# Optimization experiments

Measured on AMD Instinct MI355X. Metric: run time of the kernel, lower is better.

The kernel has to match this reference:

```python
import jax
import jax.numpy as jnp
from jax import lax
import numpy as np

D_MODEL = 1024
BATCH = 16
SEQ = 256
DEPTH = 2
DEC_BATCH = 2
DEC_SEQ = 4096
PAST_LEN = 512

GRID_W = 64
Q_BLOCK = 128
ROPE_THETA = 10000.0
EPS = 1e-6

GQA_HEADS = 8
GQA_KV_HEADS = 2
GQA_REP = GQA_HEADS // GQA_KV_HEADS
GQA_HEAD_DIM = 64
GQA_WIDTH = GQA_HEADS * GQA_HEAD_DIM
GQA_KV_WIDTH = GQA_KV_HEADS * GQA_HEAD_DIM
GLA_HEADS = 4
GLA_DK = 64
GLA_DV = 128
GLA_WIDTH = GLA_HEADS * GLA_DV
GLA_K_WIDTH = GLA_HEADS * GLA_DK
GLA_RANK = 16
GLA_NORMALIZER = 16.0
GLA_CHUNK = 64
MLA_HEADS = 4
MLA_Q_LORA = 256
MLA_KV_LORA = 256
MLA_NOPE_DIM = 64
MLA_ROPE_DIM = 32
MLA_V_DIM = 128
MLA_WIDTH = MLA_HEADS * MLA_V_DIM

IN_SPLITS = (GQA_WIDTH, GQA_KV_WIDTH, GQA_KV_WIDTH, GQA_WIDTH,
             GLA_K_WIDTH, GLA_K_WIDTH, GLA_WIDTH, GLA_WIDTH, GLA_RANK, GLA_RANK,
             MLA_Q_LORA, MLA_KV_LORA, MLA_ROPE_DIM, MLA_WIDTH,
             D_MODEL, D_MODEL, D_MODEL)
N_IN = sum(IN_SPLITS)


def rms_norm(x, g):
    xf = x.astype(jnp.float32)
    y = xf * lax.rsqrt(jnp.mean(xf * xf, axis=-1, keepdims=True) + EPS)
    return (y * g.astype(jnp.float32)).astype(x.dtype)


def rope_1d(x, pos):
    half = x.shape[-1] // 2
    freqs = ROPE_THETA ** (-jnp.arange(half, dtype=jnp.float32) / half)
    ang = pos[:, None] * freqs
    ang = ang.reshape((1, ang.shape[0]) + (1,) * (x.ndim - 3) + (half,))
    cos, sin = jnp.cos(ang), jnp.sin(ang)
    xf = x.astype(jnp.float32)
    x1, x2 = xf[..., :half], xf[..., half:]
    return jnp.concatenate([x1 * cos - x2 * sin, x1 * sin + x2 * cos], axis=-1).astype(x.dtype)


def axial_rope(x, row, col):
    h = x.shape[-1] // 2
    return jnp.concatenate([rope_1d(x[..., :h], row), rope_1d(x[..., h:], col)], axis=-1)


def block_attention(q, k, v):
    b, nq, g, r, dq = q.shape
    dv = v.shape[-1]
    scale = dq ** -0.5
    qb = q.reshape(b, nq // Q_BLOCK, Q_BLOCK, g, r, dq).swapaxes(0, 1)

    def one_block(qi):
        s = jnp.einsum('bqgrd,bkgd->bgrqk', qi, k).astype(jnp.float32) * scale
        p = jax.nn.softmax(s, axis=-1).astype(v.dtype)
        return jnp.einsum('bgrqk,bkgv->bqgrv', p, v)

    o = lax.map(one_block, qb)
    return o.swapaxes(0, 1).reshape(b, nq, g * r, dv)


def gla_chunked(q, k, v, log_a, s0):
    b, n, h, dk = q.shape
    dv = v.shape[-1]
    nc = n // GLA_CHUNK

    def chunks(t):
        return t.astype(jnp.float32).reshape((b, nc, GLA_CHUNK) + t.shape[2:]).swapaxes(0, 1)

    mask = jnp.tril(jnp.ones((GLA_CHUNK, GLA_CHUNK), dtype=bool))[None, :, :, None, None]

    def step(s, inp):
        qc, kc, vc, gc = inp
        cum = jnp.cumsum(gc, axis=1)
        last = cum[:, -1]
        o_inter = jnp.einsum('bchk,bhkv->bchv', qc * jnp.exp(cum), s)
        decay = jnp.exp(jnp.where(mask, cum[:, :, None] - cum[:, None, :], -jnp.inf))
        att = jnp.einsum('bihk,bjhk,bijhk->bhij', qc, kc, decay)
        o_intra = jnp.einsum('bhij,bjhv->bihv', att, vc)
        s_new = jnp.exp(last)[..., None] * s + jnp.einsum(
            'bjhk,bjhv->bhkv', kc * jnp.exp(last[:, None] - cum), vc)
        return s_new, o_inter + o_intra

    s_fin, o = lax.scan(step, s0.astype(jnp.float32), (chunks(q), chunks(k), chunks(v), chunks(log_a)))
    return o.swapaxes(0, 1).reshape(b, n, h, dv), s_fin


def gla_bidirectional(q, k, v, la_f, la_b, s0_f, s0_b):
    flip = lambda t: jnp.flip(t, axis=1)
    o_f, s_f = gla_chunked(q, k, v, la_f, s0_f)
    o_b, s_b = gla_chunked(flip(q), flip(k), flip(v), flip(la_b), s0_b)
    return o_f + flip(o_b), s_f, s_b


def modulation(cond, w, b):
    m = (jax.nn.silu(cond) @ w + b)[..., None, :]
    return jnp.split(m, 3, axis=-1)


def mixer(h, p, pos, cache):
    bsz, n, _ = h.shape
    z = h @ p['w_in']
    offs = [int(i) for i in np.cumsum(IN_SPLITS)[:-1]]
    (qa, ka, va, ga, qg, kg, vg, gg, rf, rb,
     qlat, kvlat, kr, gc, m1, m2, m3) = jnp.split(z, offs, axis=-1)
    is_ctx = cache is None

    qa = rms_norm(qa.reshape(bsz, n, GQA_KV_HEADS, GQA_REP, GQA_HEAD_DIM), p['g_q_norm'])
    ka = rms_norm(ka.reshape(bsz, n, GQA_KV_HEADS, GQA_HEAD_DIM), p['g_k_norm'])
    va = va.reshape(bsz, n, GQA_KV_HEADS, GQA_HEAD_DIM)
    if is_ctx:
        k_all, v_all = ka, va
    else:
        row, col = pos
        qa = axial_rope(qa, row, col)
        k_all = jnp.concatenate([cache['gqa_k'].astype(h.dtype), axial_rope(ka, row, col)], axis=1)
        v_all = jnp.concatenate([cache['gqa_v'].astype(h.dtype), va], axis=1)
    y_a = block_attention(qa, k_all, v_all).reshape(bsz, n, GQA_WIDTH)
    y_a = (y_a * jax.nn.silu(ga)) @ p['w_o_gqa']

    qg = qg.reshape(bsz, n, GLA_HEADS, GLA_DK) * (GLA_DK ** -0.5)
    kg = kg.reshape(bsz, n, GLA_HEADS, GLA_DK)
    vg = vg.reshape(bsz, n, GLA_HEADS, GLA_DV)
    la_f = jax.nn.log_sigmoid((rf @ p['w_gla_decay_fwd'] + p['b_gla_decay_fwd']).astype(jnp.float32))
    la_b = jax.nn.log_sigmoid((rb @ p['w_gla_decay_bwd'] + p['b_gla_decay_bwd']).astype(jnp.float32))
    la_f = la_f.reshape(bsz, n, GLA_HEADS, GLA_DK) / GLA_NORMALIZER
    la_b = la_b.reshape(bsz, n, GLA_HEADS, GLA_DK) / GLA_NORMALIZER
    if is_ctx:
        s0_f = jnp.zeros((bsz, GLA_HEADS, GLA_DK, GLA_DV), jnp.float32)
        s0_b = s0_f
    else:
        s0_f, s0_b = cache['gla_fwd'], cache['gla_bwd']
    o_g, s_f, s_b = gla_bidirectional(qg, kg, vg, la_f, la_b, s0_f, s0_b)
    o_g = rms_norm(o_g.astype(h.dtype), p['g_gla_out']).reshape(bsz, n, GLA_WIDTH)
    y_b = (o_g * jax.nn.silu(gg)) @ p['w_o_gla']

    cq = (rms_norm(qlat, p['g_mla_q']) @ p['w_mla_uq']).reshape(bsz, n, MLA_HEADS, MLA_NOPE_DIM + MLA_ROPE_DIM)
    q_nope, q_rope = cq[..., :MLA_NOPE_DIM], cq[..., MLA_NOPE_DIM:]
    ckv = rms_norm(kvlat, p['g_mla_kv'])
    if is_ctx:
        ckv_all, kr_all = ckv, kr
    else:
        q_rope = axial_rope(q_rope, row, col)
        kr_lat = axial_rope(kr[:, :, None, :], row, col)[:, :, 0]
        ckv_all = jnp.concatenate([cache['mla_ckv'].astype(h.dtype), ckv], axis=1)
        kr_all = jnp.concatenate([cache['mla_krope'].astype(h.dtype), kr_lat], axis=1)
    nk = ckv_all.shape[1]
    kv = (ckv_all @ p['w_mla_ukv']).reshape(bsz, nk, MLA_HEADS, MLA_NOPE_DIM + MLA_V_DIM)
    k_nope, v_c = kv[..., :MLA_NOPE_DIM], kv[..., MLA_NOPE_DIM:]
    k_c = jnp.concatenate(
        [k_nope, jnp.broadcast_to(kr_all[:, :, None, :], (bsz, nk, MLA_HEADS, MLA_ROPE_DIM))], axis=-1)
    q_c = jnp.concatenate([q_nope, q_rope], axis=-1)[:, :, :, None, :]
    y_c = block_attention(q_c, k_c, v_c).reshape(bsz, n, MLA_WIDTH)
    y_c = (y_c * jax.nn.silu(gc)) @ p['w_o_mla']

    merged = jax.nn.sigmoid(m1) * y_a + jax.nn.sigmoid(m2) * y_b + jax.nn.sigmoid(m3) * y_c
    out = merged @ p['w_out']
    ctx_tensors = (ka, va, ckv, kr, s_f, s_b) if is_ctx else None
    return out, ctx_tensors


def setup_inputs(seed: int = 0) -> dict:
    key = jax.random.key(seed)
    keys = iter(jax.random.split(key, 40))
    L, D = DEPTH, D_MODEL

    def nrm(shape, scale):
        return jax.random.normal(next(keys), shape, jnp.float32) * scale

    return {
        'x_prompt': nrm((BATCH, SEQ, D), 1.0),
        'x_sample': nrm((DEC_BATCH, DEC_SEQ, D), 1.0),
        'cache_gqa_k': nrm((DEC_BATCH, DEPTH, PAST_LEN, GQA_KV_HEADS, GQA_HEAD_DIM), 1.0),
        'cache_gqa_v': nrm((DEC_BATCH, DEPTH, PAST_LEN, GQA_KV_HEADS, GQA_HEAD_DIM), 1.0),
        'cache_mla_ckv': nrm((DEC_BATCH, DEPTH, PAST_LEN, MLA_KV_LORA), 1.0),
        'cache_mla_krope': nrm((DEC_BATCH, DEPTH, PAST_LEN, MLA_ROPE_DIM), 1.0),
        'state_gla_fwd': nrm((DEC_BATCH, DEPTH, GLA_HEADS, GLA_DK, GLA_DV), 0.5),
        'state_gla_bwd': nrm((DEC_BATCH, DEPTH, GLA_HEADS, GLA_DK, GLA_DV), 0.5),
        'c': nrm((DEC_BATCH, D), 1.0),
        'c_ctx': nrm((D,), 1.0),
        'w_mod': nrm((L, D, 3 * D), 0.5 * D ** -0.5),
        'b_mod': nrm((L, 3 * D), 0.02),
        'g_pre': 1.0 + nrm((L, D), 0.02),
        'g_post': 1.0 + nrm((L, D), 0.02),
        'w_in': nrm((L, D, N_IN), D ** -0.5),
        'g_q_norm': 1.0 + nrm((L, GQA_HEAD_DIM), 0.02),
        'g_k_norm': 1.0 + nrm((L, GQA_HEAD_DIM), 0.02),
        'w_gla_decay_fwd': nrm((L, GLA_RANK, GLA_K_WIDTH), GLA_RANK ** -0.5),
        'b_gla_decay_fwd': nrm((L, GLA_K_WIDTH), 0.1),
        'w_gla_decay_bwd': nrm((L, GLA_RANK, GLA_K_WIDTH), GLA_RANK ** -0.5),
        'b_gla_decay_bwd': nrm((L, GLA_K_WIDTH), 0.1),
        'g_gla_out': 1.0 + nrm((L, GLA_DV), 0.02),
        'g_mla_q': 1.0 + nrm((L, MLA_Q_LORA), 0.02),
        'g_mla_kv': 1.0 + nrm((L, MLA_KV_LORA), 0.02),
        'w_mla_uq': nrm((L, MLA_Q_LORA, MLA_HEADS * (MLA_NOPE_DIM + MLA_ROPE_DIM)), MLA_Q_LORA ** -0.5),
        'w_mla_ukv': nrm((L, MLA_KV_LORA, MLA_HEADS * (MLA_NOPE_DIM + MLA_V_DIM)), MLA_KV_LORA ** -0.5),
        'w_o_gqa': nrm((L, GQA_WIDTH, D), GQA_WIDTH ** -0.5),
        'w_o_gla': nrm((L, GLA_WIDTH, D), GLA_WIDTH ** -0.5),
        'w_o_mla': nrm((L, MLA_WIDTH, D), MLA_WIDTH ** -0.5),
        'w_out': nrm((L, D, D), D ** -0.5),
    }

# ... rest of the reference not shown
```

## Files before the change

kernel.hip:

```cpp
#include <hip/hip_runtime.h>
#include <hip/hip_cooperative_groups.h>
#include <cstdio>
namespace cg = cooperative_groups;

typedef unsigned short bfr;
typedef __attribute__((ext_vector_type(8))) short bf16x8;
typedef __attribute__((ext_vector_type(4))) float f32x4;
typedef __attribute__((ext_vector_type(4))) unsigned u32x4;
typedef __attribute__((ext_vector_type(2))) unsigned u32x2;

#define NROWS 12288
#define NCTX 4096
#define ZLD 6976
#define LDT 72
#define SMEM_SHORTS (4 * 128 * LDT)

#define C_QA 0
#define C_KA 512
#define C_VA 640
#define C_GA 768
#define C_QG 1280
#define C_KG 1536
#define C_VG 1792
#define C_GG 2304
// ... 222 lines not shown
                                         f32x4 (&acc)[4][NQ], bfr* sm) {
  constexpr int QI = NQ / 2;
  constexpr int STG = 4096 + QI * 2048;
  const int tid = TIDX, lane = tid & 63, wid = tid >> 6;
  const int wr = wid >> 1, wc = wid & 1;
  const int l15 = lane & 15, g = lane >> 4;
  const bfr* pp[2];
  const bfr* qp[QI];
  {
    const int r0 = tid >> 2;
    const int c = (tid & 3) ^ (((tid >> 5) & 1) * 3);
#pragma unroll
    for (int i = 0; i < 2; i++) pp[i] = P + (long)(r0 + 64 * i) * ldp + c * 8;
#pragma unroll
    for (int i = 0; i < QI; i++) qp[i] = Q + (long)(r0 + 64 * i) * ldq + c * 8;
  }
  const int nk = K >> 5;
  auto issue = [&](int T) {
    bfr* nb_ = sm + (T & 3) * STG;
    glds16(pp[0] + T * 32, nb_ + tid * 8);
    glds16(pp[1] + T * 32, nb_ + 2048 + tid * 8);
#pragma unroll
    for (int i = 0; i < QI; i++) glds16(qp[i] + T * 32, nb_ + 4096 + i * 2048 + tid * 8);
  };
  issue(0);
  issue(1);
  issue(2);
  const int pos = (g ^ (((l15 >> 3) & 1) * 3)) * 8;
  for (int kt = 0; kt < nk; kt++) {
    if (kt + 2 < nk) {
      if (QI == 2) asm volatile("s_waitcnt vmcnt(8)" ::: "memory"); else asm volatile("s_waitcnt vmcnt(6)" ::: "memory");
    } else if (kt + 1 < nk) {
      if (QI == 2) asm volatile("s_waitcnt vmcnt(4)" ::: "memory"); else asm volatile("s_waitcnt vmcnt(3)" ::: "memory");
    } else {
      asm volatile("s_waitcnt vmcnt(0)" ::: "memory");
    }
    __builtin_amdgcn_s_barrier();
    if (kt + 3 < nk) issue(kt + 3);
    const bfr* Ps = sm + (kt & 3) * STG;
    const bfr* Qs = Ps + 4096;
    bf16x8 pf[4], qf[NQ];
#pragma unroll
    for (int m = 0; m < 4; m++) pf[m] = *(const bf16x8*)(Ps + (wr * 64 + m * 16 + l15) * 32 + pos);
#pragma unroll
    for (int n = 0; n < NQ; n++) qf[n] = *(const bf16x8*)(Qs + (wc * 16 * NQ + n * 16 + l15) * 32 + pos);
#pragma unroll
    for (int m = 0; m < 4; m++)
#pragma unroll
      for (int n = 0; n < NQ; n++) acc[m][n] = mfma16(pf[m], qf[n], acc[m][n]);
  }
  __syncthreads();
}

__device__ __forceinline__ void gemm256x128(const bfr* __restrict__ P, long ldp, int pmax,
                                            const bfr* __restrict__ Q, long ldq, int K,
                                            f32x4 (&acc)[8][4], bfr* sm, int mode = 0) {
  const int tid = TIDX, lane = tid & 63, wid = tid >> 6;
  const int wr = wid >> 1, wc = wid & 1;
  const int l15 = lane & 15, g = lane >> 4;
  const bfr* pp[4];
  const bfr* qp[2];
  {
    const int r0 = tid >> 2;
    const int c = (tid & 3) ^ (((tid >> 5) & 1) * 3);
#pragma unroll
    for (int i = 0; i < 4; i++) pp[i] = P + (long)min(r0 + 64 * i, pmax - 1) * ldp + c * 8;
#pragma unroll
    for (int i = 0; i < 2; i++) qp[i] = Q + (long)(r0 + 64 * i) * ldq + c * 8;
  }
  const int nk = K >> 5;
#define GEMMW_ISSUE(T)                                                   \
  do {                                                                   \
    bfr* nb_ = sm + ((T) % 3) * 12288;                                   \
    glds16(pp[0] + (T) * 32, nb_ + tid * 8);                             \
    glds16(pp[1] + (T) * 32, nb_ + 2048 + tid * 8);                      \
    glds16(pp[2] + (T) * 32, nb_ + 4096 + tid * 8);                      \
    glds16(pp[3] + (T) * 32, nb_ + 6144 + tid * 8);                      \
    glds16(qp[0] + (T) * 32, nb_ + 8192 + tid * 8);                      \
    glds16(qp[1] + (T) * 32, nb_ + 10240 + tid * 8);                     \
  } while (0)
  GEMMW_ISSUE(0);
  GEMMW_ISSUE(1);
  const int pos = (g ^ (((l15 >> 3) & 1) * 3)) * 8;
  int st = 0;
  for (int kt = 0; kt < nk; kt++) {
    if (kt + 1 < nk) asm volatile("s_waitcnt vmcnt(6)" ::: "memory");
    else asm volatile("s_waitcnt vmcnt(0)" ::: "memory");
    __builtin_amdgcn_s_barrier();
    if (kt + 2 < nk && mode != 1) GEMMW_ISSUE(kt + 2);
    const bfr* Ps = sm + st * 12288;
    const bfr* Qs = Ps + 8192;
    st = (st == 2) ? 0 : st + 1;
    bf16x8 qf[4], pf[8];
#pragma unroll
    for (int n = 0; n < 4; n++) qf[n] = *(const bf16x8*)(Qs + (wc * 64 + n * 16 + l15) * 32 + pos);
#pragma unroll
    for (int m = 0; m < 8; m++) pf[m] = *(const bf16x8*)(Ps + (wr * 128 + m * 16 + l15) * 32 + pos);
#pragma unroll
    for (int m = 0; m < 8; m++)
#pragma unroll
      for (int n = 0; n < 4; n++) acc[m][n] = mfma16(pf[m], qf[n], acc[m][n]);
    __builtin_amdgcn_sched_group_barrier(0x100, 6, 0);
#pragma unroll
    for (int i = 0; i < 6; i++) {
      __builtin_amdgcn_sched_group_barrier(0x008, 4, 0);
      __builtin_amdgcn_sched_group_barrier(0x100, 1, 0);
    }
    __builtin_amdgcn_sched_group_barrier(0x008, 8, 0);
  }
#undef GEMMW_ISSUE
  __syncthreads();
}

__device__ __forceinline__ void phase_s0(const Params& p, bfr* sm) {
  const int tid = TIDX;
  float* rope = (float*)(p.ws + WS_ROPE);
  for (int idx = blockIdx.x * 256 + tid; idx < 1536; idx += gridDim.x * 256) {
    if (idx < 1024) {
      int pos = idx >> 4, i = idx & 15;
      float fr = powf(10000.f, -(float)i / 16.f);
      float a = (float)pos * fr;
      rope[idx] = cosf(a);
      rope[1024 + idx] = sinf(a);
    } else {
      int j = idx - 1024;
      int pos = j >> 3, i = j & 7;
      float fr = powf(10000.f, -(float)i / 8.f);
      float a = (float)pos * fr;
      rope[2048 + j] = cosf(a);
      rope[2560 + j] = sinf(a);
    }
  }
  float* smf = (float*)sm;
  float* modp = (float*)(p.ws + WS_MODP);
  for (int it = blockIdx.x; it < 768; it += gridDim.x) {
    int l = it / 384, rem = it % 384, cgp = rem >> 3, ks = rem & 7;
    int col = cgp * 64 + (tid & 63), kq = tid >> 6;
    const float* w = p.in[10] + (long)l * 1024 * 3072 + col;
    float a0 = 0.f, a1 = 0.f, a2 = 0.f;
    int k0 = ks * 128 + kq * 32;
#pragma unroll 8
    for (int k = k0; k < k0 + 32; k++) {
      float wv = w[(long)k * 3072];
      a0 += siluf(p.in[9][k]) * wv;
      a1 += siluf(p.in[8][k]) * wv;
      a2 += siluf(p.in[8][1024 + k]) * wv;
    }
    smf[(kq * 3 + 0) * 64 + (tid & 63)] = a0;
    smf[(kq * 3 + 1) * 64 + (tid & 63)] = a1;
    smf[(kq * 3 + 2) * 64 + (tid & 63)] = a2;
    __syncthreads();
    if (tid < 192) {
      int c = tid >> 6, cc = tid & 63;
      float s = smf[(0 * 3 + c) * 64 + cc] + smf[(1 * 3 + c) * 64 + cc] + smf[(2 * 3 + c) * 64 + cc] + smf[(3 * 3 + c) * 64 + cc];
      modp[((ks * 2 + l) * 3 + c) * 3072 + cgp * 64 + cc] = s;
    }
    __syncthreads();
  }
}

__device__ __forceinline__ void phase_s1(const Params& p) {
  float* modp = (float*)(p.ws + WS_MODP);
  float* mod = (float*)(p.ws + WS_MOD);
// ... 62 lines not shown
__device__ __forceinline__ void phase_prenorm0(const Params& p) {
  const int lane = TIDX & 63;
  const float* mod = (const float*)(p.ws + WS_MOD);
  bfr* H = (bfr*)(p.ws + WS_R1);
  for (int row = blockIdx.x * 4 + (TIDX >> 6); row < NROWS; row += gridDim.x * 4) {
    const float* x = xrow(p, row);
    const float* md = mod + (0 * 3 + row_cond(row)) * 3072;
    float4 v[4];
    float ss = 0.f;
#pragma unroll
    for (int i = 0; i < 4; i++) {
      v[i] = *(const float4*)(x + i * 256 + lane * 4);
      ss += v[i].x * v[i].x + v[i].y * v[i].y + v[i].z * v[i].z + v[i].w * v[i].w;
    }
    ss = wave_sum(ss);
    float rs = rsqrtf(ss * (1.f / 1024.f) + 1e-6f);
#pragma unroll
    for (int i = 0; i < 4; i++) {
      int n = i * 256 + lane * 4;
      float4 g = *(const float4*)(p.in[12] + n);
      float4 sh = *(const float4*)(md + n);
      float4 sc = *(const float4*)(md + 1024 + n);
      float h0 = v[i].x * rs * g.x * (1.f + sc.x) + sh.x;
      float h1 = v[i].y * rs * g.y * (1.f + sc.y) + sh.y;
      float h2 = v[i].z * rs * g.z * (1.f + sc.z) + sh.z;
      float h3 = v[i].w * rs * g.w * (1.f + sc.w) + sh.w;
      u32x2 o;
      o.x = pack2(h0, h1);
      o.y = pack2(h2, h3);
      *(u32x2*)(H + (long)row * 1024 + n) = o;
    }
  }
}

__device__ __forceinline__ unsigned xcc_id() { return (unsigned)__builtin_amdgcn_s_getreg((3 << 11) | 20) & 7u; }
template <class CountF>
__device__ __forceinline__ int xq_take(unsigned* ctr, int& q, int& tried, unsigned first, CountF cnt) {
  unsigned j = first;
  for (;;) {
    if (j < (unsigned)cnt(q)) return (q << 20) | (int)j;
    q = (q + 1) & 7;
    if (++tried >= 8) return -1;
    j = atomicAdd(ctr + q * 16, 1u);
  }
}

__device__ __forceinline__ void phase_inproj(const Params& p, int l, bfr* sm, int* s_item, int slot) {
  const bfr* H = (const bfr*)(p.ws + WS_R1);
  const bfr* W = (const bfr*)(p.ws + WS_WIN);
  bfr* Z = (bfr*)(p.ws + WS_Z);
  const int tid = TIDX;
  const int lane = tid & 63, wid = tid >> 6, wr = wid >> 1, wc = wid & 1;
  unsigned* ctr = (unsigned*)(p.ws + WS_CTR) + slot * 128;
  auto cnt = [](int q) { return 96 * ((28 * (q + 1)) / 8 - (28 * q) / 8); };
  int q = (int)xcc_id(), tried = 0;
  unsigned nxt = 0;
  if (tid == 0) nxt = atomicAdd(ctr + q * 16, 1u);
  for (;;) {
    if (tid == 0) *s_item = xq_take(ctr, q, tried, nxt, cnt);
    __syncthreads();
    const int it = *s_item;
    __syncthreads();
    if (it < 0) break;
    const int qq = it >> 20, j = it & 0xfffff;
    if (tid == 0) nxt = atomicAdd(ctr + q * 16, 1u);
    const int tn0 = (28 * qq) / 8, w = (28 * (qq + 1)) / 8 - tn0;
    const int tm = j / w, tn = tn0 + j % w;
    f32x4 acc[8][4];
#pragma unroll
    for (int a = 0; a < 8; a++)
#pragma unroll
      for (int b = 0; b < 4; b++) acc[a][b] = (f32x4){0.f, 0.f, 0.f, 0.f};
#ifdef PROBE_GMODE
    { int mode = (slot >= 6) ? PROBE_GMODE : 0; asm volatile("" : "+s"(mode));
#ifdef PROBE_DEGEN
      if (slot >= 6) gemm256x128(W, 1024, 256, H, 1024, 1024, acc, sm, mode); else
#endif
      gemm256x128(W + (long)tn * 256 * 1024, 1024, ZLD - tn * 256, H + (long)tm * 128 * 1024, 1024, 1024, acc, sm, mode); }
#else
    gemm256x128(W + (long)tn * 256 * 1024, 1024, ZLD - tn * 256, H + (long)tm * 128 * 1024, 1024, 1024, acc, sm);
#endif
    {
      const int g = lane >> 4, l15 = lane & 15;
#pragma unroll
      for (int pi = 0; pi < 8; pi++)
#pragma unroll
        for (int qi = 0; qi < 4; qi++) {
          u32x2 o;
          o.x = pack2(acc[pi][qi][0], acc[pi][qi][1]);
          o.y = pack2(acc[pi][qi][2], acc[pi][qi][3]);
          *(u32x2*)(sm + (wc * 64 + qi * 16 + l15) * 264 + wr * 128 + pi * 16 + g * 4) = o;
        }
      __syncthreads();
      const int ncol = min(32, (ZLD - tn * 256) >> 3);
#pragma unroll
      for (int i = 0; i < 16; i++) {
        int c = tid + 256 * i;
        int row = c >> 5, c16 = c & 31;
        if (c16 < ncol)
          *(u32x4*)(Z + (long)(tm * 128 + row) * ZLD + tn * 256 + c16 * 8) = *(const u32x4*)(sm + row * 264 + c16 * 8);
      }
      __syncthreads();
    }
  }
}

__device__ __forceinline__ void unpack8(u32x4 v, float* x) {
  x[0] = lo16(v.x); x[1] = hi16(v.x); x[2] = lo16(v.y); x[3] = hi16(v.y);
  x[4] = lo16(v.z); x[5] = hi16(v.z); x[6] = lo16(v.w); x[7] = hi16(v.w);
}
__device__ __forceinline__ u32x4 pack8(const float* y) {
  u32x4 o;
  o.x = pack2(y[0], y[1]); o.y = pack2(y[2], y[3]); o.z = pack2(y[4], y[5]); o.w = pack2(y[6], y[7]);
  return o;
}

__device__ __forceinline__ void phase_rowpost(const Params& p, int l) {
  const int lane = TIDX & 63;
  bfr* Z = (bfr*)(p.ws + WS_Z);
  const float* rope = (const float*)(p.ws + WS_ROPE);
  bfr* VTA = (bfr*)(p.ws + WS_VTA);
  bfr* KCA = (bfr*)(p.ws + WS_KCA);
  bfr* CKVC = (bfr*)(p.ws + WS_CKVC);
  bfr* KRC = (bfr*)(p.ws + WS_KRC);
  float* out = p.out;
  for (int row = blockIdx.x * 4 + (TIDX >> 6); row < NROWS + 1024; row += gridDim.x * 4) {
    if (row < NROWS) {
      const bool lat = row >= NCTX;
      const int bc = row >> 8, tc = row & 255;
      const int bl = (row - NCTX) >> 12, tl = (row - NCTX) & 4095;
      const int prow = tl >> 6, pcol = tl & 63;
      bfr* z = Z + (long)row * ZLD;
      {
        float x[8];
        unpack8(*(const u32x4*)(z + C_QA + lane * 8), x);
        float ss = 0.f;
#pragma unroll
        for (int e = 0; e < 8; e++) ss += x[e] * x[e];
        ss += __shfl_xor(ss, 1); ss += __shfl_xor(ss, 2); ss += __shfl_xor(ss, 4);
        float rs = rsqrtf(ss * (1.f / 64.f) + 1e-6f);
        int sub = lane & 7;
        const float* g = p.in[15] + l * 64 + sub * 8;
#pragma unroll
        for (int e = 0; e < 8; e++) x[e] = x[e] * rs * g[e];
        if (lat) {
          int pos = (sub >> 2) ? pcol : prow;
          bool hi = (sub & 2) != 0;
          int i0 = (sub & 1) * 8;
#pragma unroll
          for (int e = 0; e < 8; e++) {
            float yp = __shfl_xor(x[e], 2);
            float c = rope[pos * 16 + i0 + e], s = rope[1024 + pos * 16 + i0 + e];
            x[e] = hi ? (yp * s + x[e] * c) : (x[e] * c - yp * s);
// ... 452 lines not shown
#pragma unroll
      for (int nv = 0; nv < NVT; nv++) {
        f32x4 oc = (f32x4){0.f, 0.f, 0.f, 0.f};
#pragma unroll
        for (int kk = 0; kk < 2; kk++) {
          bf16x8 vb = *(const bf16x8*)(Vt + (16 * nv + l15) * LDT + kk * 32 + g * 8);
          oc = mfma16(aa[kk], vb, oc);
          bf16x8 sb = *(const bf16x8*)(St + (16 * nv + l15) * LDT + kk * 32 + g * 8);
          oc = mfma16(qa[kk], sb, oc);
        }
#pragma unroll
        for (int r = 0; r < 4; r++) {
          int i = 16 * wid + 4 * g + r;
          int tok = dir ? (N - 1 - (c * 64 + i)) : (c * 64 + i);
          OG[(long)(rowbase + tok) * 512 + h * 128 + vs0 + 16 * nv + l15] = f2bf(oc[r]);
        }
      }
    }
    __syncthreads();
#pragma unroll
    for (int mv = 0; mv < NVT; mv++) {
      st[mv] = stn[mv];
#pragma unroll
      for (int r = 0; r < 4; r++) St[(16 * mv + 4 * g + r) * LDT + 16 * wid + l15] = f2bf(st[mv][r]);
    }
  }
  __syncthreads();
  if (!lat) {
    float* so = p.out + (dir ? O_SB : O_SF) + ((long)((seq * 2 + l) * 4 + h)) * 8192 + (long)(16 * wid + l15) * 128 + vs0;
#pragma unroll
    for (int mv = 0; mv < NVT; mv++)
      *(float4*)(so + 16 * mv + 4 * g) = make_float4(st[mv][0], st[mv][1], st[mv][2], st[mv][3]);
  }
}

__device__ __forceinline__ void phase_mla_up(const Params& p, int l, bfr* sm) {
  bfr* Z = (bfr*)(p.ws + WS_Z);
  const float* rope = (const float*)(p.ws + WS_ROPE);
  const int lane = TIDX & 63, wid = TIDX >> 6, wr = wid >> 1, wc = wid & 1;
  const int g = lane >> 4;
  for (int t = blockIdx.x; t < 288 + 624 + 1024; t += gridDim.x) {
    if (t >= 912) {
      int i = t - 912;
      gla_prep_item(p, l, i >> 9, (i >> 7) & 3, (i >> 6) & 1, i & 63, sm);
      continue;
    }
    f32x4 acc[4][4];
#pragma unroll
    for (int a = 0; a < 4; a++)
#pragma unroll
      for (int b = 0; b < 4; b++) acc[a][b] = (f32x4){0.f, 0.f, 0.f, 0.f};
    if (t < 288) {
      int tn = t % 3, tm = t / 3;
      gemm128((const bfr*)(p.ws + WS_WUQ) + (long)tn * 128 * 256, 256, 128, Z + (long)tm * 128 * ZLD + C_QL, ZLD, 128, 256,
              acc, sm);
      bfr* CQ = (bfr*)(p.ws + WS_CQ);
      const float qs = 0.10206207261596577f * 1.4426950408889634f;
#pragma unroll
      for (int pi = 0; pi < 4; pi++) {
        int nb = tn * 128 + wr * 64 + pi * 16;
        int wb = nb % 96;
        bool ropet = wb >= 64;
        int part = (wb - 64) >> 4;
#pragma unroll
        for (int qi = 0; qi < 4; qi++) {
          int tok = tm * 128 + wc * 64 + qi * 16 + (lane & 15);
          float y[4] = {acc[pi][qi][0], acc[pi][qi][1], acc[pi][qi][2], acc[pi][qi][3]};
          if (ropet) {
            bool lat = tok >= NCTX;
            int tl = (tok - NCTX) & 4095;
            int pos = part ? (tl & 63) : (tl >> 6);
            bool hi = (g & 2) != 0;
            int i0 = (g & 1) * 4;
#pragma unroll
            for (int r = 0; r < 4; r++) {
              float yp = __shfl_xor(y[r], 32);
              float c = rope[2048 + pos * 8 + i0 + r], s = rope[2560 + pos * 8 + i0 + r];
              float yr = hi ? (yp * s + y[r] * c) : (y[r] * c - yp * s);
              y[r] = lat ? yr : y[r];
            }
          }
          u32x2 o;
          o.x = pack2(y[0] * qs, y[1] * qs);
          o.y = pack2(y[2] * qs, y[3] * qs);
          *(u32x2*)(CQ + (long)tok * 384 + nb + g * 4) = o;
        }
      }
    } else {
      int t2 = t - 288;
      int tn = t2 % 6, tm = t2 / 6;
      const bfr* Q;
      long ldq;
      long kbase, vbase;
      int nk, key0;
      if (tm < 32) {
        Q = Z + (long)tm * 128 * ZLD + C_KV;
        ldq = ZLD;
        int s = tm >> 1;
        key0 = (tm & 1) * 128;
        nk = 256;
        kbase = (long)s * (4 * 256 * 64);
        vbase = (long)s * 131072;
      } else {
        int r = (tm - 32) * 128;
        int b = r / 4608, within = r % 4608;
        key0 = within;
        nk = 4608;
        kbase = 16l * (4 * 256 * 64) + (long)b * (4 * 4608 * 64);
        vbase = 16l * 131072 + (long)b * (4 * 128 * 4608);
        if (within < 512) {
          Q = (const bfr*)(p.ws + WS_CKVC) + (long)(b * 512 + within) * 256;
          ldq = 256;
        } else {
          Q = Z + (long)(NCTX + b * 4096 + within - 512) * ZLD + C_KV;
          ldq = ZLD;
        }
      }
      gemm128((const bfr*)(p.ws + WS_WUKV) + (long)tn * 128 * 256, 256, 128, Q, ldq, 128, 256, acc, sm);
      bfr* KN = (bfr*)(p.ws + WS_KNOPE);
      bfr* VTC = (bfr*)(p.ws + WS_VTC);
#pragma unroll
      for (int pi = 0; pi < 4; pi++) {
        int n0 = tn * 128 + wr * 64 + pi * 16 + g * 4;
        int head = n0 / 192, w = n0 % 192;
#pragma unroll
        for (int qi = 0; qi < 4; qi++) {
          int key = key0 + wc * 64 + qi * 16 + (lane & 15);
          if (w < 64) {
            u32x2 o;
            o.x = pack2(acc[pi][qi][0], acc[pi][qi][1]);
            o.y = pack2(acc[pi][qi][2], acc[pi][qi][3]);
            *(u32x2*)(KN + kbase + ((long)head * nk + key) * 64 + w) = o;
          } else {
#pragma unroll
            for (int r = 0; r < 4; r++)
              VTC[vbase + ((long)head * 128 + (w - 64) + r) * nk + key] = f2bf(acc[pi][qi][r]);
          }
        }
      }
    }
  }
}

template <int DQ, int DV, bool MLA, int NQB>
__device__ __forceinline__ void attn_item(const Params& p, int seq, int head, int qoff, bfr* sm, int dry, int amode = 0) {
  constexpr int KLD = DQ + 8;
  constexpr int KSZ = 64 * KLD;
  constexpr int VSZ = DV * LDT;
  constexpr int BUF = KSZ + VSZ;
  constexpr int NKK = DQ / 32;
  constexpr int NDV = DV / 16;
  constexpr int NVL = DV / 32;
  const int tid = TIDX, lane = tid & 63, wid = tid >> 6, g = lane >> 4, l15 = lane & 15;
  bfr* Z = (bfr*)(p.ws + WS_Z);
  const bool lat = seq >= 16;
  const int b = seq - 16;
  const int nk = lat ? 4608 : 256;
  const int rowbase = lat ? NCTX + b * 4096 : seq * 256;
  const int nkt = nk >> 6;

  bf16x8 qf[NQB][NKK];
#pragma unroll
  for (int qb = 0; qb < NQB; qb++) {
    int qrow = rowbase + qoff + wid * (16 * NQB) + qb * 16 + l15;
    const bfr* qp = MLA ? ((const bfr*)(p.ws + WS_CQ) + (long)qrow * 384 + head * 96) : (Z + (long)qrow * ZLD + C_QA + head * 64);
#pragma unroll
    for (int kk = 0; kk < NKK; kk++) qf[qb][kk] = *(const bf16x8*)(qp + kk * 32 + g * 8);
  }

  u32x4 rk[2], rkr, rv[NVL];
  auto prefetch = [&](int kt) {
// ... 221 lines not shown
    else if (kind == 3) gla_chain_item(p, l, a0, a1, a2, a3, sm);
    else if (kind == 1) attn_item<96, 128, true, 2>(p, a0, a1, a2, sm, dry);
    else if (kind == 2) attn_item<64, 64, false, 2>(p, a0, a1, a2, sm, dry);
    else attn_item<64, 64, false, 1>(p, a0, a1, a2, sm, dry);
  }
}

__device__ __forceinline__ void phase_gla_out(const Params& p, int l) {
  const int lane = TIDX & 63;
  bfr* Z = (bfr*)(p.ws + WS_Z);
  const bfr* OF = (const bfr*)(p.ws + WS_R1);
  const bfr* OB = OF + (long)NROWS * 512;
  for (int row = blockIdx.x * 4 + (TIDX >> 6); row < NROWS; row += gridDim.x * 4) {
    float a[8], c[8], gt[8];
    unpack8(*(const u32x4*)(OF + (long)row * 512 + lane * 8), a);
    unpack8(*(const u32x4*)(OB + (long)row * 512 + lane * 8), c);
    bfr* gp = Z + (long)row * ZLD + C_GG + lane * 8;
    unpack8(*(const u32x4*)gp, gt);
    float ss = 0.f;
#pragma unroll
    for (int e = 0; e < 8; e++) {
      a[e] = bf2f(f2bf(a[e] + c[e]));
      ss += a[e] * a[e];
    }
    ss += __shfl_xor(ss, 1); ss += __shfl_xor(ss, 2); ss += __shfl_xor(ss, 4); ss += __shfl_xor(ss, 8);
    float rs = rsqrtf(ss * (1.f / 128.f) + 1e-6f);
    const float* gg = p.in[21] + l * 128 + (lane & 15) * 8;
#pragma unroll
    for (int e = 0; e < 8; e++) a[e] = a[e] * rs * gg[e] * siluf(gt[e]);
    *(u32x4*)gp = pack8(a);
  }
}

template <int NQ>
__device__ __forceinline__ void merge_tile(const Params& p, bfr* sm, int tn, int tok0) {
  bfr* Z = (bfr*)(p.ws + WS_Z);
  bfr* MG = (bfr*)(p.ws + WS_R1);
  const int lane = TIDX & 63, wid = TIDX >> 6, wr = wid >> 1, wc = wid & 1, g = lane >> 4;
  f32x4 totl[4][NQ];
#pragma unroll
  for (int a = 0; a < 4; a++)
#pragma unroll
    for (int b = 0; b < NQ; b++) totl[a][b] = (f32x4){0.f, 0.f, 0.f, 0.f};
#pragma unroll 1
  for (int seg = 0; seg < 3; seg++) {
    f32x4 acc[4][NQ];
#pragma unroll
    for (int a = 0; a < 4; a++)
#pragma unroll
      for (int b = 0; b < NQ; b++) acc[a][b] = (f32x4){0.f, 0.f, 0.f, 0.f};
    int ycol = seg == 0 ? C_GA : (seg == 1 ? C_GG : C_GC);
    int mcol = C_M1 + seg * 1024;
    const bfr* W = (const bfr*)(p.ws + WS_WOA + (unsigned long)seg * 1048576ul) + (long)tn * 128 * 512;
    gemm128q<NQ>(W, 512, Z + (long)tok0 * ZLD + ycol, ZLD, 512, acc, sm);
#pragma unroll
    for (int pi = 0; pi < 4; pi++) {
      int n0 = tn * 128 + wr * 64 + pi * 16 + g * 4;
#pragma unroll
      for (int qi = 0; qi < NQ; qi++) {
        int tok = tok0 + wc * 16 * NQ + qi * 16 + (lane & 15);
        u32x2 mr = *(const u32x2*)(Z + (long)tok * ZLD + mcol + n0);
        totl[pi][qi][0] += sigmf(lo16(mr.x)) * acc[pi][qi][0];
        totl[pi][qi][1] += sigmf(hi16(mr.x)) * acc[pi][qi][1];
        totl[pi][qi][2] += sigmf(lo16(mr.y)) * acc[pi][qi][2];
        totl[pi][qi][3] += sigmf(hi16(mr.y)) * acc[pi][qi][3];
      }
    }
  }
#pragma unroll
  for (int pi = 0; pi < 4; pi++) {
    int n0 = tn * 128 + wr * 64 + pi * 16 + g * 4;
#pragma unroll
    for (int qi = 0; qi < NQ; qi++) {
      int tok = tok0 + wc * 16 * NQ + qi * 16 + (lane & 15);
      u32x2 o;
      o.x = pack2(totl[pi][qi][0], totl[pi][qi][1]);
      o.y = pack2(totl[pi][qi][2], totl[pi][qi][3]);
      *(u32x2*)(MG + (long)tok * 1024 + n0) = o;
    }
  }
}

__device__ __forceinline__ void phase_merge(const Params& p, bfr* sm) {
  for (int t = blockIdx.x; t < 1024; t += gridDim.x) {
    if (t < 512) {
      merge_tile<4>(p, sm, t & 7, (t >> 3) * 128);
    } else {
      int u = t - 512;
      int full = 512 + (u >> 1);
      merge_tile<2>(p, sm, full & 7, (full >> 3) * 128 + (u & 1) * 64);
    }
  }
}

template <int NQ>
__device__ __forceinline__ void outproj_tile(const Params& p, bfr* sm, int tn, int tok0) {
  const bfr* MG = (const bfr*)(p.ws + WS_R1);
  float* OUT = (float*)(p.ws + WS_Z);
  const int lane = TIDX & 63, wid = TIDX >> 6, wr = wid >> 1, wc = wid & 1, g = lane >> 4;
  f32x4 acc[4][NQ];
#pragma unroll
  for (int a = 0; a < 4; a++)
#pragma unroll
    for (int b = 0; b < NQ; b++) acc[a][b] = (f32x4){0.f, 0.f, 0.f, 0.f};
  gemm128q<NQ>((const bfr*)(p.ws + WS_WOUT) + (long)tn * 128 * 1024, 1024, MG + (long)tok0 * 1024, 1024, 1024, acc, sm);
#pragma unroll
  for (int pi = 0; pi < 4; pi++) {
    int n0 = tn * 128 + wr * 64 + pi * 16 + g * 4;
#pragma unroll
    for (int qi = 0; qi < NQ; qi++) {
      int tok = tok0 + wc * 16 * NQ + qi * 16 + (lane & 15);
      *(float4*)(OUT + (long)tok * 1024 + n0) = make_float4(acc[pi][qi][0], acc[pi][qi][1], acc[pi][qi][2], acc[pi][qi][3]);
    }
  }
}
__device__ __forceinline__ void phase_outproj(const Params& p, bfr* sm) {
  for (int t = blockIdx.x; t < 1024; t += gridDim.x) {
    if (t < 512) {
      outproj_tile<4>(p, sm, t & 7, (t >> 3) * 128);
    } else {
      int u = t - 512;
      int full = 512 + (u >> 1);
      outproj_tile<2>(p, sm, full & 7, (full >> 3) * 128 + (u & 1) * 64);
    }
  }
}

__device__ __forceinline__ void phase_post(const Params& p, int l) {
  const int lane = TIDX & 63;
  const float* mod = (const float*)(p.ws + WS_MOD);
  const float* OUT = (const float*)(p.ws + WS_Z);
  bfr* H = (bfr*)(p.ws + WS_R1);
  for (int row = blockIdx.x * 4 + (TIDX >> 6); row < NROWS; row += gridDim.x * 4) {
    const float* x = (l == 0) ? xrow(p, row) : (p.out + (long)row * 1024);
    const float* md = mod + (l * 3 + row_cond(row)) * 3072;
    float4 v[4];
    float ss = 0.f;
#pragma unroll
    for (int i = 0; i < 4; i++) {
      v[i] = *(const float4*)(OUT + (long)row * 1024 + i * 256 + lane * 4);
      ss += v[i].x * v[i].x + v[i].y * v[i].y + v[i].z * v[i].z + v[i].w * v[i].w;
    }
    ss = wave_sum(ss);
    float rs = rsqrtf(ss * (1.f / 1024.f) + 1e-6f);
    float ss2 = 0.f;
#pragma unroll
    for (int i = 0; i < 4; i++) {
      int n = i * 256 + lane * 4;
      float4 g = *(const float4*)(p.in[13] + l * 1024 + n);
      float4 gt = *(const float4*)(md + 2048 + n);
      float4 xv = *(const float4*)(x + n);
      v[i].x = xv.x + gt.x * (v[i].x * rs * g.x);
      v[i].y = xv.y + gt.y * (v[i].y * rs * g.y);
      v[i].z = xv.z + gt.z * (v[i].z * rs * g.z);
      v[i].w = xv.w + gt.w * (v[i].w * rs * g.w);
      *(float4*)(p.out + (long)row * 1024 + n) = v[i];
      ss2 += v[i].x * v[i].x + v[i].y * v[i].y + v[i].z * v[i].z + v[i].w * v[i].w;
    }
// ... 144 lines not shown
```

Measured before the change: 1.582 ms.

## Add K=64 double-buffered 128x128 GEMM and use it across projections

Introduces a gemm128k64 routine that stages K=64 slices with an XOR swizzle and double buffering, and switches the input projection, MLA up-projections, branch merge and output projection to it. The input projection drops from 256x128 to 128x128 tiles, which doubles the tile count to give more parallel work and a smaller epilogue staging footprint. Each staged slice carries more K work per barrier. The trade-offs are a shallower two-stage pipeline that waits for all loads (vmcnt(0)) before each step, and lower arithmetic intensity per tile in the input projection. gemm256x128 is templated on NQ and its probe mode is removed, though it no longer appears to be used here.

After: 1.512 ms. -4.5%, faster.

```diff
diff --git a/kernel.hip b/kernel.hip
--- a/kernel.hip
+++ b/kernel.hip
@@ -298,63 +298,120 @@
   __syncthreads();
 }
 
+template <int NQ>
 __device__ __forceinline__ void gemm256x128(const bfr* __restrict__ P, long ldp, int pmax,
                                             const bfr* __restrict__ Q, long ldq, int K,
-                                            f32x4 (&acc)[8][4], bfr* sm, int mode = 0) {
+                                            f32x4 (&acc)[8][NQ], bfr* sm) {
+  constexpr int QI = NQ / 2;
+  constexpr int STG = 8192 + QI * 2048;
   const int tid = TIDX, lane = tid & 63, wid = tid >> 6;
   const int wr = wid >> 1, wc = wid & 1;
   const int l15 = lane & 15, g = lane >> 4;
   const bfr* pp[4];
-  const bfr* qp[2];
+  const bfr* qp[QI];
   {
     const int r0 = tid >> 2;
     const int c = (tid & 3) ^ (((tid >> 5) & 1) * 3);
 #pragma unroll
     for (int i = 0; i < 4; i++) pp[i] = P + (long)min(r0 + 64 * i, pmax - 1) * ldp + c * 8;
 #pragma unroll
-    for (int i = 0; i < 2; i++) qp[i] = Q + (long)(r0 + 64 * i) * ldq + c * 8;
+    for (int i = 0; i < QI; i++) qp[i] = Q + (long)(r0 + 64 * i) * ldq + c * 8;
   }
   const int nk = K >> 5;
-#define GEMMW_ISSUE(T)                                                   \
-  do {                                                                   \
-    bfr* nb_ = sm + ((T) % 3) * 12288;                                   \
-    glds16(pp[0] + (T) * 32, nb_ + tid * 8);                             \
-    glds16(pp[1] + (T) * 32, nb_ + 2048 + tid * 8);                      \
-    glds16(pp[2] + (T) * 32, nb_ + 4096 + tid * 8);                      \
-    glds16(pp[3] + (T) * 32, nb_ + 6144 + tid * 8);                      \
-    glds16(qp[0] + (T) * 32, nb_ + 8192 + tid * 8);                      \
-    glds16(qp[1] + (T) * 32, nb_ + 10240 + tid * 8);                     \
-  } while (0)
-  GEMMW_ISSUE(0);
-  GEMMW_ISSUE(1);
+  auto issue = [&](int T, int stg) {
+    bfr* nb_ = sm + stg * STG;
+    glds16(pp[0] + T * 32, nb_ + tid * 8);
+    glds16(pp[1] + T * 32, nb_ + 2048 + tid * 8);
+    glds16(pp[2] + T * 32, nb_ + 4096 + tid * 8);
+    glds16(pp[3] + T * 32, nb_ + 6144 + tid * 8);
+#pragma unroll
+    for (int i = 0; i < QI; i++) glds16(qp[i] + T * 32, nb_ + 8192 + i * 2048 + tid * 8);
+  };
+  issue(0, 0);
+  issue(1, 1);
   const int pos = (g ^ (((l15 >> 3) & 1) * 3)) * 8;
   int st = 0;
   for (int kt = 0; kt < nk; kt++) {
-    if (kt + 1 < nk) asm volatile("s_waitcnt vmcnt(6)" ::: "memory");
-    else asm volatile("s_waitcnt vmcnt(0)" ::: "memory");
+    if (kt + 1 < nk) {
+      if (QI == 2) asm volatile("s_waitcnt vmcnt(6)" ::: "memory"); else asm volatile("s_waitcnt vmcnt(5)" ::: "memory");
+    } else {
+      asm volatile("s_waitcnt vmcnt(0)" ::: "memory");
+    }
     __builtin_amdgcn_s_barrier();
-    if (kt + 2 < nk && mode != 1) GEMMW_ISSUE(kt + 2);
-    const bfr* Ps = sm + st * 12288;
+    if (kt + 2 < nk) issue(kt + 2, st == 0 ? 2 : st - 1);
+    const bfr* Ps = sm + st * STG;
     const bfr* Qs = Ps + 8192;
     st = (st == 2) ? 0 : st + 1;
-    bf16x8 qf[4], pf[8];
-#pragma unroll
-    for (int n = 0; n < 4; n++) qf[n] = *(const bf16x8*)(Qs + (wc * 64 + n * 16 + l15) * 32 + pos);
+    bf16x8 qf[NQ], pf[8];
+#pragma unroll
+    for (int n = 0; n < NQ; n++) qf[n] = *(const bf16x8*)(Qs + (wc * 16 * NQ + n * 16 + l15) * 32 + pos);
 #pragma unroll
     for (int m = 0; m < 8; m++) pf[m] = *(const bf16x8*)(Ps + (wr * 128 + m * 16 + l15) * 32 + pos);
 #pragma unroll
     for (int m = 0; m < 8; m++)
 #pragma unroll
-      for (int n = 0; n < 4; n++) acc[m][n] = mfma16(pf[m], qf[n], acc[m][n]);
-    __builtin_amdgcn_sched_group_barrier(0x100, 6, 0);
+      for (int n = 0; n < NQ; n++) acc[m][n] = mfma16(pf[m], qf[n], acc[m][n]);
+    __builtin_amdgcn_sched_group_barrier(0x100, NQ + 2, 0);
 #pragma unroll
     for (int i = 0; i < 6; i++) {
-      __builtin_amdgcn_sched_group_barrier(0x008, 4, 0);
+      __builtin_amdgcn_sched_group_barrier(0x008, NQ, 0);
       __builtin_amdgcn_sched_group_barrier(0x100, 1, 0);
     }
-    __builtin_amdgcn_sched_group_barrier(0x008, 8, 0);
-  }
-#undef GEMMW_ISSUE
+    __builtin_amdgcn_sched_group_barrier(0x008, 2 * NQ, 0);
+  }
+  __syncthreads();
+}
+
+template <int NQ>
+__device__ __forceinline__ void gemm128k64(const bfr* __restrict__ P, long ldp, int pmax,
+                                           const bfr* __restrict__ Q, long ldq, int K,
+                                           f32x4 (&acc)[4][NQ], bfr* sm) {
+  constexpr int STG = 8192 + 2048 * NQ;
+  const int tid = TIDX, lane = tid & 63, wid = tid >> 6;
+  const int wr = wid >> 1, wc = wid & 1;
+  const int l15 = lane & 15, g = lane >> 4;
+  const bfr* pp[4];
+  const bfr* qp[NQ];
+  {
+    const int r0 = tid >> 3;
+    const int c = (tid & 7) ^ ((tid >> 4) & 7);
+#pragma unroll
+    for (int i = 0; i < 4; i++) pp[i] = P + (long)min(r0 + 32 * i, pmax - 1) * ldp + c * 8;
+#pragma unroll
+    for (int i = 0; i < NQ; i++) qp[i] = Q + (long)(r0 + 32 * i) * ldq + c * 8;
+  }
+  const int nk = K >> 6;
+#pragma unroll
+  for (int i = 0; i < 4; i++) glds16(pp[i], sm + i * 2048 + tid * 8);
+#pragma unroll
+  for (int i = 0; i < NQ; i++) glds16(qp[i], sm + 8192 + i * 2048 + tid * 8);
+  const int swz = l15 >> 1;
+  for (int kt = 0; kt < nk; kt++) {
+    asm volatile("s_waitcnt vmcnt(0)" ::: "memory");
+    __builtin_amdgcn_s_barrier();
+    if (kt + 1 < nk) {
+      bfr* nb = sm + ((kt + 1) & 1) * STG;
+#pragma unroll
+      for (int i = 0; i < 4; i++) glds16(pp[i] + (kt + 1) * 64, nb + i * 2048 + tid * 8);
+#pragma unroll
+      for (int i = 0; i < NQ; i++) glds16(qp[i] + (kt + 1) * 64, nb + 8192 + i * 2048 + tid * 8);
+    }
+    const bfr* Ps = sm + (kt & 1) * STG;
+    const bfr* Qs = Ps + 8192;
+#pragma unroll
+    for (int kk = 0; kk < 2; kk++) {
+      bf16x8 pf[4], qf[NQ];
+      const int pos = ((kk * 4 + g) ^ swz) * 8;
+#pragma unroll
+      for (int m = 0; m < 4; m++) pf[m] = *(const bf16x8*)(Ps + (wr * 64 + m * 16 + l15) * 64 + pos);
+#pragma unroll
+      for (int n = 0; n < NQ; n++) qf[n] = *(const bf16x8*)(Qs + (wc * 16 * NQ + n * 16 + l15) * 64 + pos);
+#pragma unroll
+      for (int m = 0; m < 4; m++)
+#pragma unroll
+        for (int n = 0; n < NQ; n++) acc[m][n] = mfma16(pf[m], qf[n], acc[m][n]);
+    }
+  }
   __syncthreads();
 }
 
@@ -523,7 +580,7 @@
   const int tid = TIDX;
   const int lane = tid & 63, wid = tid >> 6, wr = wid >> 1, wc = wid & 1;
   unsigned* ctr = (unsigned*)(p.ws + WS_CTR) + slot * 128;
-  auto cnt = [](int q) { return 96 * ((28 * (q + 1)) / 8 - (28 * q) / 8); };
+  auto cnt = [](int q) { return 96 * ((55 * (q + 1)) / 8 - (55 * q) / 8); };
   int q = (int)xcc_id(), tried = 0;
   unsigned nxt = 0;
   if (tid == 0) nxt = atomicAdd(ctr + q * 16, 1u);
@@ -535,41 +592,33 @@
     if (it < 0) break;
     const int qq = it >> 20, j = it & 0xfffff;
     if (tid == 0) nxt = atomicAdd(ctr + q * 16, 1u);
-    const int tn0 = (28 * qq) / 8, w = (28 * (qq + 1)) / 8 - tn0;
+    const int tn0 = (55 * qq) / 8, w = (55 * (qq + 1)) / 8 - tn0;
     const int tm = j / w, tn = tn0 + j % w;
-    f32x4 acc[8][4];
-#pragma unroll
-    for (int a = 0; a < 8; a++)
+    f32x4 acc[4][4];
+#pragma unroll
+    for (int a = 0; a < 4; a++)
 #pragma unroll
       for (int b = 0; b < 4; b++) acc[a][b] = (f32x4){0.f, 0.f, 0.f, 0.f};
-#ifdef PROBE_GMODE
-    { int mode = (slot >= 6) ? PROBE_GMODE : 0; asm volatile("" : "+s"(mode));
-#ifdef PROBE_DEGEN
-      if (slot >= 6) gemm256x128(W, 1024, 256, H, 1024, 1024, acc, sm, mode); else
-#endif
-      gemm256x128(W + (long)tn * 256 * 1024, 1024, ZLD - tn * 256, H + (long)tm * 128 * 1024, 1024, 1024, acc, sm, mode); }
-#else
-    gemm256x128(W + (long)tn * 256 * 1024, 1024, ZLD - tn * 256, H + (long)tm * 128 * 1024, 1024, 1024, acc, sm);
-#endif
+    gemm128k64<4>(W + (long)tn * 128 * 1024, 1024, ZLD - tn * 128, H + (long)tm * 128 * 1024, 1024, 1024, acc, sm);
     {
       const int g = lane >> 4, l15 = lane & 15;
 #pragma unroll
-      for (int pi = 0; pi < 8; pi++)
+      for (int pi = 0; pi < 4; pi++)
 #pragma unroll
         for (int qi = 0; qi < 4; qi++) {
           u32x2 o;
           o.x = pack2(acc[pi][qi][0], acc[pi][qi][1]);
           o.y = pack2(acc[pi][qi][2], acc[pi][qi][3]);
-          *(u32x2*)(sm + (wc * 64 + qi * 16 + l15) * 264 + wr * 128 + pi * 16 + g * 4) = o;
+          *(u32x2*)(sm + (wc * 64 + qi * 16 + l15) * 136 + wr * 64 + pi * 16 + g * 4) = o;
         }
       __syncthreads();
-      const int ncol = min(32, (ZLD - tn * 256) >> 3);
-#pragma unroll
-      for (int i = 0; i < 16; i++) {
+      const int ncol = (ZLD - tn * 128) >> 3;
+#pragma unroll
+      for (int i = 0; i < 8; i++) {
         int c = tid + 256 * i;
-        int row = c >> 5, c16 = c & 31;
+        int row = c >> 4, c16 = c & 15;
         if (c16 < ncol)
-          *(u32x4*)(Z + (long)(tm * 128 + row) * ZLD + tn * 256 + c16 * 8) = *(const u32x4*)(sm + row * 264 + c16 * 8);
+          *(u32x4*)(Z + (long)(tm * 128 + row) * ZLD + tn * 128 + c16 * 8) = *(const u32x4*)(sm + row * 136 + c16 * 8);
       }
       __syncthreads();
     }
@@ -1128,8 +1177,8 @@
       for (int b = 0; b < 4; b++) acc[a][b] = (f32x4){0.f, 0.f, 0.f, 0.f};
     if (t < 288) {
       int tn = t % 3, tm = t / 3;
-      gemm128((const bfr*)(p.ws + WS_WUQ) + (long)tn * 128 * 256, 256, 128, Z + (long)tm * 128 * ZLD + C_QL, ZLD, 128, 256,
-              acc, sm);
+      gemm128k64<4>((const bfr*)(p.ws + WS_WUQ) + (long)tn * 128 * 256, 256, 128, Z + (long)tm * 128 * ZLD + C_QL, ZLD, 256,
+                    acc, sm);
       bfr* CQ = (bfr*)(p.ws + WS_CQ);
       const float qs = 0.10206207261596577f * 1.4426950408889634f;
 #pragma unroll
@@ -1192,7 +1241,7 @@
           ldq = ZLD;
         }
       }
-      gemm128((const bfr*)(p.ws + WS_WUKV) + (long)tn * 128 * 256, 256, 128, Q, ldq, 128, 256, acc, sm);
+      gemm128k64<4>((const bfr*)(p.ws + WS_WUKV) + (long)tn * 128 * 256, 256, 128, Q, ldq, 256, acc, sm);
       bfr* KN = (bfr*)(p.ws + WS_KNOPE);
       bfr* VTC = (bfr*)(p.ws + WS_VTC);
 #pragma unroll
@@ -1520,7 +1569,7 @@
     int ycol = seg == 0 ? C_GA : (seg == 1 ? C_GG : C_GC);
     int mcol = C_M1 + seg * 1024;
     const bfr* W = (const bfr*)(p.ws + WS_WOA + (unsigned long)seg * 1048576ul) + (long)tn * 128 * 512;
-    gemm128q<NQ>(W, 512, Z + (long)tok0 * ZLD + ycol, ZLD, 512, acc, sm);
+    gemm128k64<NQ>(W, 512, 128, Z + (long)tok0 * ZLD + ycol, ZLD, 512, acc, sm);
 #pragma unroll
     for (int pi = 0; pi < 4; pi++) {
       int n0 = tn * 128 + wr * 64 + pi * 16 + g * 4;
@@ -1571,7 +1620,7 @@
   for (int a = 0; a < 4; a++)
 #pragma unroll
     for (int b = 0; b < NQ; b++) acc[a][b] = (f32x4){0.f, 0.f, 0.f, 0.f};
-  gemm128q<NQ>((const bfr*)(p.ws + WS_WOUT) + (long)tn * 128 * 1024, 1024, MG + (long)tok0 * 1024, 1024, 1024, acc, sm);
+  gemm128k64<NQ>((const bfr*)(p.ws + WS_WOUT) + (long)tn * 128 * 1024, 1024, 128, MG + (long)tok0 * 1024, 1024, 1024, acc, sm);
 #pragma unroll
   for (int pi = 0; pi < 4; pi++) {
     int n0 = tn * 128 + wr * 64 + pi * 16 + g * 4;
```
